# Performance work log

Hardware: AMD Instinct MI355X
Metric: run time of the kernel (lower is better)

## Reference

```python
import math
import jax, jax.numpy as jnp
from jax import lax
import numpy as np

D_MODEL = 1024
BATCH = 8
SEQ = 4096
DEPTH = 4

GRID_W = 64
CTX_LEN = 256
EPS = 1e-6

MLA_HEADS = 4
MLA_Q_LORA = 256
MLA_KV_LORA = 128
MLA_NOPE = 128
MLA_ROPE = 64
MLA_V = 128
MLA_WIDTH = MLA_HEADS * MLA_V
MLA_SCALE = (MLA_NOPE + MLA_ROPE) ** -0.5
ROPE_BASE = 10000.0
Q_BLOCK = 128

CM_GROUPS = 4
CM_WIDTH = 256
CM_GROUP_DIM = CM_WIDTH // CM_GROUPS
CM_CHUNK = 128

SSD_WIDTH = 256
SSD_HEAD_DIM = 64
SSD_HEADS = SSD_WIDTH // SSD_HEAD_DIM
SSD_GROUPS = 2
SSD_STATE = 128
SSD_CONV = 3
SSD_CHUNK = 128
SSD_CONV_DIM = SSD_WIDTH + 2 * SSD_GROUPS * SSD_STATE

MIX_WIDTH = MLA_WIDTH + CM_WIDTH + SSD_WIDTH
D_FF = 4 * D_MODEL

IN_PARTS = [MLA_Q_LORA, MLA_KV_LORA, MLA_ROPE, 2 * CM_WIDTH, SSD_WIDTH, SSD_CONV_DIM, 2 * SSD_HEADS]
IN_WIDTH = sum(IN_PARTS)
IN_SPLIT_IDX = [int(i) for i in np.cumsum(IN_PARTS)[:-1]]


def rmsnorm(x, g):
    xf = x.astype(jnp.float32)
    y = xf * lax.rsqrt(jnp.mean(xf * xf, axis=-1, keepdims=True) + EPS)
    return (y * g.astype(jnp.float32)).astype(x.dtype)


def layernorm(x, g):
    xf = x.astype(jnp.float32)
    mu = jnp.mean(xf, axis=-1, keepdims=True)
    var = jnp.mean(jnp.square(xf - mu), axis=-1, keepdims=True)
    return ((xf - mu) * lax.rsqrt(var + EPS) * g.astype(jnp.float32)).astype(x.dtype)


def modulate(h, shift, scale):
    return h * (1 + scale) + shift


def split_projection(p):
    return jnp.split(p, IN_SPLIT_IDX, axis=-1)


def axial_rope_angles(n_tokens):
    rows_n = n_tokens // GRID_W
    row = jnp.repeat(jnp.arange(rows_n, dtype=jnp.float32), GRID_W)
    col = jnp.tile(jnp.arange(GRID_W, dtype=jnp.float32), rows_n)
    axis_dim = MLA_ROPE // 2
    inv_freq = ROPE_BASE ** (-jnp.arange(0, axis_dim, 2, dtype=jnp.float32) / axis_dim)
    return row[:, None] * inv_freq, col[:, None] * inv_freq


def rotate_half(x, ang):
    x1, x2 = jnp.split(x, 2, axis=-1)
    cos = jnp.cos(ang)[None, :, None, :].astype(x.dtype)
    sin = jnp.sin(ang)[None, :, None, :].astype(x.dtype)
    return jnp.concatenate([x1 * cos - x2 * sin, x1 * sin + x2 * cos], axis=-1)


def apply_axial_rope(x, ang_row, ang_col):
    xr, xc = jnp.split(x, 2, axis=-1)
    return jnp.concatenate([rotate_half(xr, ang_row), rotate_half(xc, ang_col)], axis=-1)


def mla_q(x_q, g_q, w_uq):
    b, l, _ = x_q.shape
    q = (rmsnorm(x_q, g_q) @ w_uq).reshape(b, l, MLA_HEADS, MLA_NOPE + MLA_ROPE)
    return q[..., :MLA_NOPE], q[..., MLA_NOPE:]


def mla_kv(x_kv, x_kr, g_kv, w_ukv):
    b, l, _ = x_kv.shape
    kv = (rmsnorm(x_kv, g_kv) @ w_ukv).reshape(b, l, MLA_HEADS, MLA_NOPE + MLA_V)
    return kv[..., :MLA_NOPE], x_kr[:, :, None, :], kv[..., MLA_NOPE:]


def join_heads(nope, rope):
    rope = jnp.broadcast_to(rope, nope.shape[:-1] + (MLA_ROPE,))
    return jnp.concatenate([nope, rope], axis=-1)


def softmax_attend(q, k, v):
    s = jnp.einsum('bqhd,bkhd->bhqk', q, k).astype(jnp.float32) * MLA_SCALE
    p = jax.nn.softmax(s, axis=-1).astype(v.dtype)
    return jnp.einsum('bhqk,bkhd->bqhd', p, v)


def blocked_attention(q, k, v):
    b, l, h, d = q.shape
    nb = l // Q_BLOCK
    qb = q.reshape(b, nb, Q_BLOCK, h, d).transpose(1, 0, 2, 3, 4)
    o = lax.map(lambda blk: softmax_attend(blk, k, v), qb)
    return o.transpose(1, 0, 2, 3, 4).reshape(b, l, h * v.shape[-1])


def chunk_token_mlp(x_cm, g_norm, w_s, b_s):
    b, l, _ = x_cm.shape
    u, v = jnp.split(jax.nn.gelu(x_cm), 2, axis=-1)
    v = layernorm(v, g_norm).reshape(b, l // CM_CHUNK, CM_CHUNK, CM_GROUPS, CM_GROUP_DIM)
    v = jnp.einsum('gts,bcsgd->bctgd', w_s, v) + b_s.T[:, :, None]
    return u * v.reshape(b, l, CM_WIDTH)


def depthwise_conv(x, w, bias):
    ch = x.shape[-1]
    y = lax.conv_general_dilated(x, w[:, None, :], window_strides=(1,),
                                 padding=[(SSD_CONV // 2, SSD_CONV // 2)],
                                 dimension_numbers=('NWC', 'WIO', 'NWC'),
                                 feature_group_count=ch)
    return y + bias


def segsum(a):
    t = a.shape[-1]
    x = jnp.broadcast_to(a[..., None], a.shape + (t,))
    x = jnp.where(jnp.tril(jnp.ones((t, t), dtype=bool), -1), x, 0.0)
    xs = jnp.cumsum(x, axis=-2)
    return jnp.where(jnp.tril(jnp.ones((t, t), dtype=bool), 0), xs, -jnp.inf)


def ssd_chunked_scan(x, a, bm, cm, init_state, want_y):
    b, l, h, p = x.shape
    nc = l // SSD_CHUNK
    x = x.reshape(b, nc, SSD_CHUNK, h, p)
    bm = bm.reshape(b, nc, SSD_CHUNK, h, -1)
    cm = cm.reshape(b, nc, SSD_CHUNK, h, -1)
    a = a.reshape(b, nc, SSD_CHUNK, h).transpose(0, 3, 1, 2)
    a_cum = jnp.cumsum(a, axis=-1)
    decay_to_end = jnp.exp(a_cum[..., -1:] - a_cum).transpose(0, 2, 3, 1)[..., None]
    chunk_states = jnp.einsum('bclhn,bclhp->bchpn', bm * decay_to_end, x)
    states = jnp.concatenate([init_state[:, None], chunk_states], axis=1)
    chunk_decay = jnp.exp(segsum(jnp.pad(a_cum[..., -1], ((0, 0), (0, 0), (1, 0)))))
    states = jnp.einsum('bhzc,bchpn->bzhpn', chunk_decay, states)
    final_state = states[:, -1]
    if not want_y:
        return None, final_state
    scores = jnp.einsum('bclhn,bcshn->bhcls', cm, bm) * jnp.exp(segsum(a))
    y_diag = jnp.einsum('bhcls,bcshp->bclhp', scores, x)
    decay_from_start = jnp.exp(a_cum).transpose(0, 2, 3, 1)[..., None]
    y_off = jnp.einsum('bclhn,bchpn->bclhp', cm * decay_from_start, states[:, :-1])
    return (y_diag + y_off).reshape(b, l, h, p), final_state


def flip_seq(t, rev):
    return jnp.flip(t, axis=1) if rev else t


def ssd_mixer(z, xbc, dt_raw, conv_w, conv_b, dt_bias, a_log, d_skip, g_norm, init_states, want_y):
    b, l, _ = xbc.shape
    f32 = jnp.float32
    xbc = jax.nn.silu(depthwise_conv(xbc, conv_w, conv_b)).astype(f32)
    xs, bm, cm = jnp.split(xbc, [SSD_WIDTH, SSD_WIDTH + SSD_GROUPS * SSD_STATE], axis=-1)
    xs = xs.reshape(b, l, SSD_HEADS, SSD_HEAD_DIM)
    rep = SSD_HEADS // SSD_GROUPS
    bm = jnp.repeat(bm.reshape(b, l, SSD_GROUPS, SSD_STATE), rep, axis=2)
    cm = jnp.repeat(cm.reshape(b, l, SSD_GROUPS, SSD_STATE), rep, axis=2)
    dt = jax.nn.softplus(dt_raw.astype(f32).reshape(b, l, 2, SSD_HEADS) + dt_bias.astype(f32))
    a = -jnp.exp(a_log.astype(f32))
    d = d_skip.astype(f32)
    ys, finals = [], []
    for direction in range(2):
        rev = direction == 1
        dt_d = flip_seq(dt[:, :, direction], rev)
        x_d = flip_seq(xs, rev)
        y_d, fin = ssd_chunked_scan(x_d * dt_d[..., None], dt_d * a[direction],
                                    flip_seq(bm, rev), flip_seq(cm, rev),
                                    init_states[direction].astype(f32), want_y)
        finals.append(fin)
        if want_y:
            ys.append(flip_seq(y_d, rev) + d[direction][:, None] * xs)
    final_states = jnp.stack(finals)
    if not want_y:
        return None, final_states
    y = (ys[0] + ys[1]).reshape(b, l, SSD_WIDTH).astype(z.dtype)
    return rmsnorm(y * jax.nn.silu(z), g_norm), final_states


def sq_relu_mlp(h, w1, w2):
    return jnp.square(jax.nn.relu(h @ w1)) @ w2


def setup_inputs(seed: int = 0) -> dict:
    key = jax.random.key(seed)
    ks = jax.random.split(key, 32)
    f32 = jnp.float32

    def nrm(k, shape, scale):
        return jax.random.normal(k, shape, f32) * scale

    def gain(k, shape):
        return 1.0 + 0.05 * jax.random.normal(k, shape, f32)

    dt0 = jnp.exp(jax.random.uniform(ks[20], (DEPTH, 2, SSD_HEADS), f32, math.log(1e-3), math.log(1e-1)))
    return {
        'x': nrm(ks[0], (BATCH, SEQ, D_MODEL), 1.0),
        'c': nrm(ks[1], (BATCH, D_MODEL), 1.0),
        'ctx': nrm(ks[2], (BATCH, CTX_LEN, D_MODEL), 1.0),
        'c_ctx': nrm(ks[3], (D_MODEL,), 1.0),
        'w_ada': nrm(ks[4], (DEPTH, D_MODEL, 6 * D_MODEL), 0.5 * D_MODEL ** -0.5),
        'b_ada': nrm(ks[5], (DEPTH, 6 * D_MODEL), 0.02),
        'g_pre_mix': gain(ks[6], (DEPTH, D_MODEL)),
        'g_post_mix': gain(ks[7], (DEPTH, D_MODEL)),
        'g_pre_ff': gain(ks[8], (DEPTH, D_MODEL)),
        'g_post_ff': gain(ks[9], (DEPTH, D_MODEL)),
        'w_in': nrm(ks[10], (DEPTH, D_MODEL, IN_WIDTH), D_MODEL ** -0.5),
        'g_q': gain(ks[11], (DEPTH, MLA_Q_LORA)),
        'w_uq': nrm(ks[12], (DEPTH, MLA_Q_LORA, MLA_HEADS * (MLA_NOPE + MLA_ROPE)), MLA_Q_LORA ** -0.5),
        'g_kv': gain(ks[13], (DEPTH, MLA_KV_LORA)),
        'w_ukv': nrm(ks[14], (DEPTH, MLA_KV_LORA, MLA_HEADS * (MLA_NOPE + MLA_V)), MLA_KV_LORA ** -0.5),
        'cm_norm_g': gain(ks[15], (DEPTH, CM_WIDTH)),
        'cm_w_s': nrm(ks[16], (DEPTH, CM_GROUPS, CM_CHUNK, CM_CHUNK), CM_CHUNK ** -0.5),
        'cm_b_s': 1.0 + nrm(ks[17], (DEPTH, CM_GROUPS, CM_CHUNK), 0.02),
        'ssd_conv_w': nrm(ks[18], (DEPTH, SSD_CONV, SSD_CONV_DIM), SSD_CONV ** -0.5),
        'ssd_conv_b': nrm(ks[19], (DEPTH, SSD_CONV_DIM), 0.02),
        'ssd_dt_bias': dt0 + jnp.log(-jnp.expm1(-dt0)),
        'ssd_a_log': jnp.log(jax.random.uniform(ks[21], (DEPTH, 2, SSD_HEADS), f32, 1.0, 16.0)),
        'ssd_d': gain(ks[22], (DEPTH, 2, SSD_HEADS)),
        'ssd_norm_g': gain(ks[23], (DEPTH, SSD_WIDTH)),
        'w_out': nrm(ks[24], (DEPTH, MIX_WIDTH, D_MODEL), MIX_WIDTH ** -0.5),
        'w_ff1': nrm(ks[25], (DEPTH, D_MODEL, D_FF), D_MODEL ** -0.5),
        'w_ff2': nrm(ks[26], (DEPTH, D_FF, D_MODEL), D_FF ** -0.5),
    }


def reference(x, c, ctx, c_ctx, w_ada, b_ada, g_pre_mix, g_post_mix, g_pre_ff, g_post_ff,
              w_in, g_q, w_uq, g_kv, w_ukv, cm_norm_g, cm_w_s, cm_b_s,
              ssd_conv_w, ssd_conv_b, ssd_dt_bias, ssd_a_log, ssd_d, ssd_norm_g,
              w_out, w_ff1, w_ff2):
    b, n_lat, _ = x.shape
    n_ctx = ctx.shape[1]
    ang_row, ang_col = axial_rope_angles(n_lat)
# ... rest of the reference not shown
```

## Files before the change

### kernel.hip

```cpp
#include <hip/hip_runtime.h>
#include <hip/hip_cooperative_groups.h>
#include <cstdio>
namespace cg = cooperative_groups;

#define DI __device__ __forceinline__
typedef unsigned short u16;
using bf16x8 = __attribute__((ext_vector_type(8))) short;
using s16x4 = __attribute__((ext_vector_type(4))) short;
using f32x16 = __attribute__((ext_vector_type(16))) float;
using u32x4 = __attribute__((ext_vector_type(4))) unsigned;
using u32x2 = __attribute__((ext_vector_type(2))) unsigned;
using f32x4 = __attribute__((ext_vector_type(4))) float;
typedef __bf16 bf2_t __attribute__((ext_vector_type(2)));
typedef float f2_t __attribute__((ext_vector_type(2)));
#define MFMA(a, b, c) __builtin_amdgcn_mfma_f32_32x32x16_bf16((a), (b), (c), 0, 0, 0)

constexpr int NB = 8, SEQ = 4096, CTX = 256, SP = 4352, T = NB * SP, D = 1024, DFF = 4096;
constexpr int NIN = 1992, NINP = 2048, NCH = 34, DEPTH = 4;
constexpr int NTHR = 512;
constexpr int VT = 256;
constexpr int VSMEM = 75 * 1024;
constexpr int SMEM_BYTES = 2 * VSMEM;
constexpr float EPS = 1e-6f;

// ... 4 lines not shown
  float* out;
  u16 *wt_in, *wt_uq, *wt_ukv, *wt_out, *wt_ff1, *wt_ff2, *wsb;
  float *mod, *ropetab, *atot, *xctx;
  u16 *P, *Q, *Kn, *Kr, *Vt, *Hd;
  u16* Y;
  float* dtraw;
  u16* H;
  float* CS;
  u16* F;
  float* ytmp;
  int* cnt;
};

DI int ltid() { int t = threadIdx.x; asm volatile("" : "+v"(t)); return t; }
DI int lbid() { int t = blockIdx.x; asm volatile("" : "+s"(t)); return t; }
DI int crow(int e, int h) { return (e & 3) + 8 * (e >> 2) + 4 * h; }
DI unsigned pack2(float a, float b) {
  f2_t v = {a, b};
  bf2_t r = __builtin_convertvector(v, bf2_t);
  return __builtin_bit_cast(unsigned, r);
}
DI u16 f2bf(float a) { return (u16)(pack2(a, 0.f) & 0xffffu); }
DI float bf2f(u16 v) { return __uint_as_float(((unsigned)v) << 16); }
DI float bflo(unsigned w) { return __uint_as_float(w << 16); }
DI float bfhi(unsigned w) { return __uint_as_float(w & 0xffff0000u); }
DI bf16x8 pack8(float a0, float a1, float a2, float a3, float a4, float a5, float a6, float a7) {
  u32x4 u;
  u.x = pack2(a0, a1); u.y = pack2(a2, a3); u.z = pack2(a4, a5); u.w = pack2(a6, a7);
  return __builtin_bit_cast(bf16x8, u);
}
// ... 39 lines not shown
  _Pragma("unroll") for (int i = 0; i < 4; ++i) {                            \
    ra[i] = *(const u32x4*)(ga + (size_t)(64 * i) * lda + (kt_) * 64);       \
    rb[i] = *(const u32x4*)(gb + (size_t)(64 * i) * ldb + (kt_) * 64);       \
  }
#define SWRITE(st_)                                                          \
  _Pragma("unroll") for (int i = 0; i < 4; ++i) {                            \
    *(u32x4*)((st_) + wofs + 64 * i * LS) = ra[i];                           \
    *(u32x4*)((st_) + 256 * LS + wofs + 64 * i * LS) = rb[i];                \
  }
#define FREAD(dst_, st_, kk_)                                                                      \
  _Pragma("unroll") for (int i = 0; i < 4; ++i) af[dst_][i] = *(const bf16x8*)((st_) + aofs + i * 32 * LS + (kk_) * 16); \
  _Pragma("unroll") for (int j = 0; j < 2; ++j) bfr[dst_][j] = *(const bf16x8*)((st_) + bofs + j * 32 * LS + (kk_) * 16);
#define MMAS(src_)                                                           \
  _Pragma("unroll") for (int i = 0; i < 4; ++i)                              \
  _Pragma("unroll") for (int j = 0; j < 2; ++j) acc[i][j] = MFMA(bfr[src_][j], af[src_][i], acc[i][j]);
  const int nk = K >> 6;
  bf16x8 af[2][4], bfr[2][2];
  GLOAD(0);
  __syncthreads();
  SWRITE(base);
  if (nk > 1) { GLOAD(1); }
  __syncthreads();
  FREAD(0, base, 0);
  for (int kt = 0; kt < nk; ++kt) {
    u16* cur = base + (kt & 1) * STAGE;
    u16* nxt = base + ((kt + 1) & 1) * STAGE;
    FREAD(1, cur, 1);
    if (kt + 1 < nk) { SWRITE(nxt); }
    MMAS(0);
    __builtin_amdgcn_sched_barrier(0);
    if (kt + 2 < nk) { GLOAD(kt + 2); }
    FREAD(0, cur, 2);
    MMAS(1);
    __builtin_amdgcn_sched_barrier(0);
    FREAD(1, cur, 3);
    MMAS(0);
    __builtin_amdgcn_sched_barrier(0);
    __syncthreads();
    if (kt + 1 < nk) { FREAD(0, nxt, 0); }
    MMAS(1);
    __builtin_amdgcn_sched_barrier(0);
  }
#undef GLOAD
#undef SWRITE
#undef FREAD
#undef MMAS
#pragma unroll
  for (int i = 0; i < 4; ++i)
#pragma unroll
    for (int j = 0; j < 2; ++j) elem(m0 + wm * 128 + i * 32, n0 + wn * 64 + j * 32, acc[i][j], r, h);
  u16* stg = base + wid * (128 * 72);
  if (HAS_T && useT(wn)) {
#pragma unroll
    for (int i = 0; i < 4; ++i)
#pragma unroll
      for (int j = 0; j < 2; ++j)
#pragma unroll
// ... 183 lines not shown
        w.y = pack2(h2, h3);
        *(u32x2*)(p.H + (size_t)row * D + col) = w;
      }
    }
}

DI void ew_phase(const Params& p, int layer, int kind) {
  const int tid = ltid(), lane = tid & 63, wid = __builtin_amdgcn_readfirstlane(tid >> 6);
  for (int rg = lbid(); rg < T / 8; rg += gridDim.x) ew_row(p, layer, kind, rg * 8 + wid, lane);
}

constexpr int CNT_STRIDE = 160;
DI void tile_done(int* cnt, int tm) {
  asm volatile("s_waitcnt vmcnt(0)" ::: "memory");
  __syncthreads();
  if (ltid() == 0) __hip_atomic_fetch_add(cnt + tm, 1, __ATOMIC_RELEASE, __HIP_MEMORY_SCOPE_AGENT);
}
template <class ConvF>
DI void ew_consume(const Params& p, int* cnt, int need, int layer, int kind, bool skip_ctx, int nconv, ConvF conv,
                   char* smem) {
  int* sh = (int*)(smem + SMEM_BYTES - 16);
  const int tid = ltid(), lane = tid & 63, wid = __builtin_amdgcn_readfirstlane(tid >> 6);
  for (;;) {
    __syncthreads();
    if (tid == 0) *sh = __hip_atomic_fetch_add(cnt + 136, 1, __ATOMIC_RELAXED, __HIP_MEMORY_SCOPE_AGENT);
    __syncthreads();
    const int q = *sh;
    if (q >= nconv + 544) break;
    if (q < nconv) { conv(q); continue; }
    const int c = q - nconv, mseq = c >> 2, j = mseq >> 3, bb = mseq & 7, tm = bb * 17 + j;
    if (skip_ctx && j == 16) continue;
// ... 12 lines not shown
  const int per = ncols / 2;
  const u16* ptr = base + (size_t)(m0 + row) * ld + half * per;
  float ss = 0.f;
  for (int i = 0; i < per; i += 8) {
    u32x4 v = *(const u32x4*)(ptr + i);
#pragma unroll
    for (int e = 0; e < 8; ++e) {
      float f = uw(v, e);
      ss += f * f;
    }
  }
  ss += __shfl_xor(ss, 1);
  if (half == 0) rs[row] = rsqrtf(ss / (float)ncols + EPS);
}

DI void qkv_tasks(const Params& p, char* smem) {
  float* rs = (float*)(smem + 2 * 2 * 256 * 72 * 2);
  const int MT = T / 256;
  auto noT = [](int, int, u32x4) {};
  auto neverT = [](int) { return false; };
  for (int t = lbid(); t < MT * 3; t += gridDim.x) {
    const int tm = t / 3, tn = t % 3, m0 = tm * 256;
    __syncthreads();
    row_rstd(p.P, NINP, 256, m0, rs);
    const bool lat = (m0 % SP) < SEQ;
    const int s0 = m0 % SP;
    gemm_tile<false>(
        p.P, NINP, p.wt_uq, 256, 256, m0, tn * 256, smem,
        [&](int mb, int nb, f32x16& acc, int r, int h) {
          const int rowl = mb - m0 + r;
          const float sc = rs[rowl];
#pragma unroll
          for (int e = 0; e < 16; ++e) acc[e] *= sc;
          const int cb = nb % 192;
          if (lat && cb >= 128) {
            const int s = s0 + rowl;
            const int pos = (cb == 128) ? (s >> 6) : (s & 63);
#pragma unroll
            for (int e = 0; e < 8; ++e) {
              const int j = crow(e, h);
              const float cs = p.ropetab[2 * (pos * 16 + j)], sn = p.ropetab[2 * (pos * 16 + j) + 1];
              const float x1 = acc[e], x2 = acc[e + 8];
              acc[e] = x1 * cs - x2 * sn;
              acc[e + 8] = x1 * sn + x2 * cs;
            }
          }
        },
        [&](int row, int col, u32x4 v) { *(u32x4*)(p.Q + (size_t)row * 768 + col) = v; }, noT, neverT);
  }
  for (int t = lbid(); t < MT * 4; t += gridDim.x) {
    const int tm = t / 4, tn = t % 4, m0 = tm * 256;
    const int b = m0 / SP, s0 = m0 % SP;
    const bool lat = s0 < SEQ;
    __syncthreads();
    row_rstd(p.P + 256, NINP, 128, m0, rs);
    if (tn == 0) {
      for (int idx = ltid(); idx < 256 * 32; idx += NTHR) {
        const int rowl = idx >> 5, q = idx & 31, blk = q >> 4, j = q & 15;
        const u16* src = p.P + (size_t)(m0 + rowl) * NINP + 384 + blk * 32 + j;
        float x1 = bf2f(src[0]), x2 = bf2f(src[16]);
        float o1 = x1, o2 = x2;
        if (lat) {
          const int s = s0 + rowl;
          const int pos = blk == 0 ? (s >> 6) : (s & 63);
          const float cs = p.ropetab[2 * (pos * 16 + j)], sn = p.ropetab[2 * (pos * 16 + j) + 1];
// ... 8 lines not shown
    const int n0 = tn * 256;
    u16* vbase = p.Vt + (size_t)(b * 4 + tn) * 128 * SP + s0;
    gemm_tile<true>(
        p.P + 256, NINP, p.wt_ukv, 128, 128, m0, n0, smem,
        [&](int mb, int nb, f32x16& acc, int r, int h) {
          const float sc = rs[mb - m0 + r];
#pragma unroll
          for (int e = 0; e < 16; ++e) acc[e] *= sc;
        },
        [&](int row, int col, u32x4 v) { *(u32x4*)(p.Kn + (size_t)row * 512 + tn * 128 + (col - n0)) = v; },
        [&](int col, int row, u32x4 v) { *(u32x4*)(vbase + (size_t)(col - n0 - 128) * SP + (row - m0)) = v; },
        [](int wn) { return wn >= 2; });
  }
}

DI void cm_tasks(const Params& p, int layer, char* smem) {
  const int ftid = ltid(), vb = ftid >> 8, tid = ftid & 255;
  u16* vnT = (u16*)(smem + vb * VSMEM);
  const int lane = tid & 63, wid = tid >> 6, r = lane & 31, h = lane >> 5;
  const float* gn = p.cm_norm_g + layer * 256;
  const float* bs = p.cm_b_s + layer * 512;
  for (int t0 = lbid() * 2; t0 < NB * NCH; t0 += gridDim.x * 2) {
    const int task = t0 + vb;
    const int row0 = task * 128;
    __syncthreads();
#pragma unroll 4
    for (int i = 0; i < 32; ++i) {
      const int s = wid * 32 + i;
      const u16* src = p.P + (size_t)(row0 + s) * NINP + 704;
      float v[4];
      float sum = 0.f;
#pragma unroll
      for (int q = 0; q < 4; ++q) {
        v[q] = gelu_f(bf2f(src[lane + 64 * q]));
        sum += v[q];
      }
      const float mean = wave_sum(sum) * (1.f / 256.f);
// ... 50 lines not shown
  c.ba = *(const f32x4*)(cb); c.bb = *(const f32x4*)(cb + 4);
  return c;
}
DI float convw_get(const f32x4& a, const f32x4& b, int e) { return e < 4 ? a[e & 3] : b[e & 3]; }
DI void conv8(const Params& p, const ConvW& c, int row, int ch, bool hasPrev, bool hasNext, float out[8]) {
  const u16* base = p.P + (size_t)row * NINP + 1216 + ch;
  u32x4 cur = *(const u32x4*)base;
  u32x4 prv = *(const u32x4*)(base - (hasPrev ? NINP : 0));
  u32x4 nxt = *(const u32x4*)(base + (hasNext ? NINP : 0));
  const float mp = hasPrev ? 1.f : 0.f, mn = hasNext ? 1.f : 0.f;
#pragma unroll
  for (int e = 0; e < 8; ++e) {
    float y = convw_get(c.w0a, c.w0b, e) * (mp * uw(prv, e)) + convw_get(c.w1a, c.w1b, e) * uw(cur, e) +
              convw_get(c.w2a, c.w2b, e) * (mn * uw(nxt, e)) + convw_get(c.ba, c.bb, e);
    out[e] = silu_f(y);
  }
}

DI void ssd_dt_arrays(const Params& p, int layer, int row0, int hh, int t, float* arr) {
  float* dt0 = arr;
  float* dt1 = arr + 128;
  float* c0 = arr + 256;
  float* s1 = arr + 384;
  float* a0 = arr + 512;
  float* a1 = arr + 640;
  const float d0 = softplus_f(p.dtraw[(size_t)(row0 + t) * 8 + hh] + p.dt_bias[layer * 8 + hh]);
  const float d1 = softplus_f(p.dtraw[(size_t)(row0 + t) * 8 + 4 + hh] + p.dt_bias[layer * 8 + 4 + hh]);
  dt0[t] = d0;
  dt1[t] = d1;
  a0[t] = -d0 * __expf(p.a_log[layer * 8 + hh]);
// ... 12 lines not shown
  float* s1 = arr + 384;
  const float* a0 = arr + 512;
  const float* a1 = arr + 640;
  const int lane = t & 63, w = t >> 6;
  const float x0 = a0[t], o0 = a0[t ^ 64], x1 = a1[t], o1 = a1[t ^ 64];
  const float tot_o0 = wave_sum(o0), tot_o1 = wave_sum(o1), tot_x1 = wave_sum(x1);
  float p0 = wave_incl_prefix(x0, lane);
  float p1 = wave_incl_prefix(x1, lane);
  if (w == 1) p0 += tot_o0;
  float sf = tot_x1 - p1 + x1;
  if (w == 0) sf += tot_o1;
  c0[t] = p0;
  s1[t] = sf;
}

DI void ssd_s1_tasks(const Params& p, int layer, char* smem) {
  const int ftid = ltid(), vb = ftid >> 8, tid = ftid & 255;
  u16* xsT0 = (u16*)(smem + vb * VSMEM);
  u16* xsT1 = xsT0 + 64 * 136;
  u16* BT = xsT1 + 64 * 136;
  float* arr = (float*)(BT + 128 * 136);
  float* w0 = arr + 768;
  float* w1 = w0 + 128;
  const int lane = tid & 63, wid = tid >> 6, r = lane & 31, h = lane >> 5;
  for (int t0 = lbid() * 2; t0 < NB * NCH * 4; t0 += gridDim.x * 2) {
    const int task = t0 + vb;
    const int hh = task & 3, bc = task >> 2, c = bc % NCH, b = bc / NCH;
    const int g = hh >> 1;
    const int row0 = bc * 128;
    const bool cPrev = (c != 0 && c != 32), cNext = (c != 31 && c != 33);
    __syncthreads();
    if (tid < 128) ssd_dt_arrays(p, layer, row0, hh, tid, arr);
    __syncthreads();
    if (tid < 128) ssd_cum_arrays(tid, arr);
    __syncthreads();
    if (tid < 128) {
      const float* dt0 = arr;
      const float* dt1 = arr + 128;
      const float* c0 = arr + 256;
      const float* s1 = arr + 384;
      w0[tid] = __expf(c0[127] - c0[tid]) * dt0[tid];
      w1[tid] = __expf(s1[0] - s1[tid]) * dt1[tid];
      if (tid == 0) {
        p.atot[((size_t)bc * 2 + 0) * 4 + hh] = c0[127];
        p.atot[((size_t)bc * 2 + 1) * 4 + hh] = s1[0];
      }
    }
    __syncthreads();
    const ConvW cwx = load_convw(p, layer, hh * 64 + (tid & 7) * 8);
#pragma unroll 4
    for (int i = 0; i < 4; ++i) {
      const int id = tid + VT * i, t = id >> 3, cp = id & 7;
      float v[8];
      conv8(p, cwx, row0 + t, hh * 64 + cp * 8, cPrev || t > 0, cNext || t < 127, v);
      const float f0 = w0[t], f1 = w1[t];
#pragma unroll
      for (int e = 0; e < 8; ++e) {
        xsT0[(cp * 8 + e) * 136 + t] = f2bf(v[e] * f0);
        xsT1[(cp * 8 + e) * 136 + t] = f2bf(v[e] * f1);
      }
    }
    const ConvW cwb = load_convw(p, layer, 256 + g * 128 + (tid & 15) * 8);
#pragma unroll 4
    for (int i = 0; i < 8; ++i) {
      const int id = tid + VT * i, t = id >> 4, cp = id & 15;
      float v[8];
      conv8(p, cwb, row0 + t, 256 + g * 128 + cp * 8, cPrev || t > 0, cNext || t < 127, v);
#pragma unroll
      for (int e = 0; e < 8; ++e) BT[(cp * 8 + e) * 136 + t] = f2bf(v[e]);
    }
    __syncthreads();
#pragma unroll
    for (int d = 0; d < 2; ++d) {
      const u16* xsT = d ? xsT1 : xsT0;
#pragma unroll
      for (int pb = 0; pb < 2; ++pb) {
        f32x16 acc;
#pragma unroll
        for (int e = 0; e < 16; ++e) acc[e] = 0.f;
#pragma unroll
        for (int kk = 0; kk < 8; ++kk) {
          bf16x8 a = *(const bf16x8*)(xsT + (pb * 32 + r) * 136 + kk * 16 + h * 8);
          bf16x8 bb = *(const bf16x8*)(BT + (wid * 32 + r) * 136 + kk * 16 + h * 8);
          acc = MFMA(a, bb, acc);
        }
// ... 79 lines not shown
#pragma unroll
    for (int i = 0; i < 2; ++i)
#pragma unroll
      for (int e = 0; e < 16; ++e) y[i][e] = 0.f;
#pragma unroll 1
    for (int sb = 0; sb < 4; ++sb) {
      f32x16 gt;
#pragma unroll
      for (int e = 0; e < 16; ++e) gt[e] = 0.f;
#pragma unroll
      for (int kk = 0; kk < 8; ++kk) {
        bf16x8 a = *(const bf16x8*)(Bg + (sb * 32 + r) * 136 + kk * 16 + h * 8);
        gt = MFMA(a, cf[kk], gt);
      }
      f32x16 wv;
#pragma unroll
      for (int e = 0; e < 16; ++e) {
        const int s = sb * 32 + crow(e, h);
        const float a0 = (l >= s) ? (c0l - ah[256 + s]) : -1e30f;
        const float a1 = (l <= s) ? (s1l - ah[384 + s]) : -1e30f;
        const float f = __expf(a0) * ah[s] + __expf(a1) * ah[128 + s];
        wv[e] = gt[e] * f;
      }
      bf16x8 wp0 = pack8(wv[0], wv[1], wv[2], wv[3], wv[4], wv[5], wv[6], wv[7]);
      bf16x8 wp1 = pack8(wv[8], wv[9], wv[10], wv[11], wv[12], wv[13], wv[14], wv[15]);
#pragma unroll
      for (int pb = 0; pb < 2; ++pb) {
        const u16* xrow = xsT + (hd2 * 64 + pb * 32 + r) * 136 + sb * 32 + 4 * h;
        s16x4 lo0 = *(const s16x4*)(xrow), hi0 = *(const s16x4*)(xrow + 8);
        s16x4 lo1 = *(const s16x4*)(xrow + 16), hi1 = *(const s16x4*)(xrow + 24);
        bf16x8 a0 = __builtin_shufflevector(lo0, hi0, 0, 1, 2, 3, 4, 5, 6, 7);
        bf16x8 a1 = __builtin_shufflevector(lo1, hi1, 0, 1, 2, 3, 4, 5, 6, 7);
        y[pb] = MFMA(a0, wp0, y[pb]);
        y[pb] = MFMA(a1, wp1, y[pb]);
      }
    }
#pragma unroll 1
// ... 53 lines not shown
    const float rstd = rsqrtf(ss * (1.f / 256.f) + EPS);
    const float* gn = p.ssd_norm_g + layer * 256;
#pragma unroll 4
    for (int i = 0; i < 32; ++i) {
      const int ch0 = (i >> 2) * 32 + 8 * (i & 3) + 4 * h;
      f32x4 v = *(const f32x4*)(p.ytmp + (size_t)(row0 + l) * 256 + ch0);
      f32x4 gv = *(const f32x4*)(gn + ch0);
      u32x2 w;
      w.x = pack2(v.x * rstd * gv.x, v.y * rstd * gv.y);
      w.y = pack2(v.z * rstd * gv.z, v.w * rstd * gv.w);
      *(u32x2*)(p.H + (size_t)(row0 + l) * D + 768 + ch0) = w;
    }
  }
}

DI void attn_qk(const u16* Ks, const bf16x8 (&qf)[1], const u16* qs, f32x16 (&st)[2], int r, int h) {
#pragma unroll
  for (int kb = 0; kb < 2; ++kb)
#pragma unroll
    for (int e = 0; e < 16; ++e) st[kb][e] = 0.f;
  const u16* kp = Ks + r * 200 + h * 8;
#pragma unroll
  for (int kk = 0; kk < 12; ++kk) {
    bf16x8 k0 = *(const bf16x8*)(kp + kk * 16);
    bf16x8 k1 = *(const bf16x8*)(kp + 32 * 200 + kk * 16);
    bf16x8 q;
    if (kk < 1) q = qf[kk];
    else q = *(const bf16x8*)(qs + (kk - 1) * 512);
    st[0] = MFMA(k0, q, st[0]);
    st[1] = MFMA(k1, q, st[1]);
  }
}
DI void attn_softmax(f32x16 (&st)[2], f32x16 (&o)[4], bf16x8 (&pf)[4], float& m_run, float& l_run, float sc) {
  float mx = st[0][0];
#pragma unroll
  for (int kb = 0; kb < 2; ++kb)
#pragma unroll
    for (int e = 0; e < 16; ++e) mx = fmaxf(mx, st[kb][e]);
  mx = fmaxf(mx, __shfl_xor(mx, 32));
  const float m_new = fmaxf(m_run, mx * sc);
  const float alpha = __builtin_amdgcn_exp2f(m_run - m_new);
  m_run = m_new;
  float ls = 0.f;
#pragma unroll
  for (int kb = 0; kb < 2; ++kb)
#pragma unroll
    for (int e = 0; e < 16; ++e) {
      float pv = __builtin_amdgcn_exp2f(fmaf(st[kb][e], sc, -m_new));
      ls += pv;
      st[kb][e] = pv;
    }
  l_run = l_run * alpha + ls;
#pragma unroll
  for (int i = 0; i < 4; ++i)
#pragma unroll
    for (int e = 0; e < 16; ++e) o[i][e] *= alpha;
#pragma unroll
  for (int ks = 0; ks < 4; ++ks) {
    const int kb = ks >> 1, s2 = ks & 1;
    pf[ks] = pack8(st[kb][8 * s2], st[kb][8 * s2 + 1], st[kb][8 * s2 + 2], st[kb][8 * s2 + 3], st[kb][8 * s2 + 4],
                   st[kb][8 * s2 + 5], st[kb][8 * s2 + 6], st[kb][8 * s2 + 7]);
  }
}
DI void attn_pv(const u16* Vs, const bf16x8 (&pf)[4], f32x16 (&o)[4], int r, int h) {
#pragma unroll
  for (int ks = 0; ks < 4; ++ks) {
#pragma unroll
    for (int db = 0; db < 4; ++db) {
      const u16* vr = Vs + (db * 32 + r) * 68 + ks * 16 + 4 * h;
      s16x4 lo = *(const s16x4*)vr, hi = *(const s16x4*)(vr + 8);
      bf16x8 a = __builtin_shufflevector(lo, hi, 0, 1, 2, 3, 4, 5, 6, 7);
// ... 8 lines not shown
  const int tid = ltid(), lane = tid & 63, wid = __builtin_amdgcn_readfirstlane(tid >> 6), r = lane & 31, h = lane >> 5;
  const bool late = wid >= 4;
  u16* qs = Vs0 + 2 * 128 * 68 + wid * (11 * 512) + lane * 8;
  const float sc = 0.07216878364870322f * 1.4426950408889634f;
  for (int task = lbid(); task < NB * 4 * 17; task += gridDim.x) {
    int b, hd, qt;
    if (task < 512) {
      qt = task & 15; hd = (task >> 4) & 3; b = task >> 6;
    } else {
      const int t2 = task - 512;
      qt = 16; hd = t2 & 3; b = t2 >> 2;
    }
    const int koff = (qt < 16) ? 0 : SEQ;
    const int nkt = ((qt < 16) ? SP : CTX) / 64;
    const int qrow = b * SP + qt * 256 + wid * 32 + r;
    bf16x8 qf[1];
#pragma unroll
    for (int kk = 0; kk < 1; ++kk) qf[kk] = *(const bf16x8*)(p.Q + (size_t)qrow * 768 + hd * 192 + kk * 16 + h * 8);
#pragma unroll
    for (int kk = 1; kk < 12; ++kk)
      *(bf16x8*)(qs + (kk - 1) * 512) = *(const bf16x8*)(p.Q + (size_t)qrow * 768 + hd * 192 + kk * 16 + h * 8);
    f32x16 o[4];
#pragma unroll
    for (int i = 0; i < 4; ++i)
#pragma unroll
      for (int e = 0; e < 16; ++e) o[i][e] = 0.f;
    bf16x8 pf[4];
#pragma unroll
    for (int i = 0; i < 4; ++i)
#pragma unroll
      for (int e = 0; e < 8; ++e) pf[i][e] = 0;
    float m_run = -1e30f, l_run = 0.f;
    u32x4 kn[2], kr[1], vv[2];
    const u16* knb = p.Kn + ((size_t)(b * SP + koff) + (tid >> 4)) * 512 + hd * 128 + (tid & 15) * 8;
    const u16* krb = p.Kr + ((size_t)(b * SP + koff) + (tid >> 3)) * 64 + (tid & 7) * 8;
    const u16* vb = p.Vt + ((size_t)(b * 4 + hd) * 128 + (tid >> 3)) * SP + koff + (tid & 7) * 8;
// ... 36 lines not shown
    const float ltot = l_run + __shfl_xor(l_run, 32);
    const float inv = 1.f / ltot;
    u16* orow = p.H + (size_t)qrow * D + hd * 128;
#pragma unroll
    for (int db = 0; db < 4; ++db)
#pragma unroll
      for (int q4 = 0; q4 < 4; ++q4) {
        u32x2 w;
        w.x = pack2(o[db][4 * q4] * inv, o[db][4 * q4 + 1] * inv);
        w.y = pack2(o[db][4 * q4 + 2] * inv, o[db][4 * q4 + 3] * inv);
        *(u32x2*)(orow + db * 32 + 8 * q4 + 4 * h) = w;
      }
  }
}

constexpr int NPHASE = 2 + DEPTH * 7;

DI void conv_item_ffn(const Params& p, int layer, int q, char* smem) {
#pragma unroll 1
  for (int u = 0; u < 8; ++u) {
    const int tile = q * 8 + u;
    if (tile < 1024) conv_tile(p.w_ff1 + (size_t)layer * D * DFF, D, DFF, p.wt_ff1, nullptr, tile >> 6, tile & 63, smem);
    else conv_tile(p.w_ff2 + (size_t)layer * DFF * D, DFF, D, p.wt_ff2, nullptr, (tile - 1024) >> 4, (tile - 1024) & 15, smem);
  }
}
DI void conv_item_mix(const Params& p, int layer, int q, char* smem) {
#pragma unroll 1
  for (int u = 0; u < 8; ++u) {
    int tile = q * 8 + u;
    if (tile < 512) { conv_tile(p.w_in + (size_t)layer * D * NIN, D, NIN, p.wt_in, nullptr, tile >> 5, tile & 31, smem); continue; }
    tile -= 512;
// ... 5 lines not shown
    tile -= 256;
    for (int i = ltid(); i < 4096; i += NTHR) p.wsb[tile * 4096 + i] = f2bf(p.cm_w_s[(size_t)layer * 65536 + tile * 4096 + i]);
  }
}

DI void run_phase(const Params& p, int ph, char* smem) {
  if (ph == 0) { prologue_phase(p, smem); return; }
  const int MT = T / 256;
  auto noT = [](int, int, u32x4) {};
  auto neverT = [](int) { return false; };
  if (ph == 1) {
    ew_phase(p, 0, 0);
    for (int q = lbid(); q < 108; q += gridDim.x) conv_item_mix(p, 0, q, smem);
    return;
  }
  const int layer = (ph - 2) / 7, sub = (ph - 2) % 7;
  const bool last = layer == DEPTH - 1;
  switch (sub) {
    case 0: {
      for (int it = 0;; ++it) {
        const int t = xcd_tile(it, MT * 8);
        if (t < 0) break;
        const int tm = t >> 3, tn = t & 7;
        gemm_tile<false>(
            p.H, D, p.wt_in, D, D, tm * 256, tn * 256, smem,
            [&](int mb, int nb, f32x16& acc, int r, int h) {
              if (nb == 1984) {
                f32x4 v = {acc[0], acc[1], acc[2], acc[3]};
                *(f32x4*)(p.dtraw + (size_t)(mb + r) * 8 + 4 * h) = v;
              }
            },
            [&](int row, int col, u32x4 v) { *(u32x4*)(p.P + (size_t)row * NINP + col) = v; }, noT, neverT);
      }
    } break;
    case 1: {
      qkv_tasks(p, smem);
      cm_tasks(p, layer, smem);
      ssd_s1_tasks(p, layer, smem);
    } break;
    case 2: ssd_scan_phase(p); break;
    case 3: {
      attn_tasks(p, smem);
      ssd_s3_tasks(p, layer, smem);
    } break;
    case 4: {
      int* cnt = p.cnt + (2 * layer) * CNT_STRIDE;
      for (int it = 0;; ++it) {
        const int t = xcd_tile(it, MT * 4, last ? 4 : 0);
        if (t < 0) break;
        const int tm = t >> 2, tn = t & 3;
        gemm_tile<false>(
            p.H, D, p.wt_out, D, D, tm * 256, tn * 256, smem, [](int, int, f32x16&, int, int) {},
            [&](int row, int col, u32x4 v) { *(u32x4*)(p.Y + (size_t)row * D + col) = v; }, noT, neverT);
        tile_done(cnt, tm);
      }
      ew_consume(p, cnt, 4, layer, 1, last, 256, [&](int q) { conv_item_ffn(p, layer, q, smem); }, smem);
    } break;
    case 5: {
      for (int it = 0;; ++it) {
        const int t = xcd_tile(it, MT * 16, last ? 16 : 0);
        if (t < 0) break;
        const int tm = t >> 4, tn = t & 15;
        gemm_tile<false>(
            p.H, D, p.wt_ff1, D, D, tm * 256, tn * 256, smem,
            [](int, int, f32x16& acc, int, int) {
#pragma unroll
              for (int e = 0; e < 16; ++e) {
                float v = fmaxf(acc[e], 0.f);
                acc[e] = v * v;
              }
            },
            [&](int row, int col, u32x4 v) { *(u32x4*)(p.Hd + (size_t)row * DFF + col) = v; }, noT, neverT);
      }
    } break;
    case 6: {
      int* cnt = p.cnt + (2 * layer + 1) * CNT_STRIDE;
      for (int it = 0;; ++it) {
        const int t = xcd_tile(it, MT * 4, last ? 4 : 0);
        if (t < 0) break;
        const int tm = t >> 2, tn = t & 3;
        gemm_tile<false>(
            p.Hd, DFF, p.wt_ff2, DFF, DFF, tm * 256, tn * 256, smem, [](int, int, f32x16&, int, int) {},
            [&](int row, int col, u32x4 v) { *(u32x4*)(p.F + (size_t)row * D + col) = v; }, noT, neverT);
        tile_done(cnt, tm);
      }
      if (last) ew_consume(p, cnt, 4, DEPTH, 2, true, 0, [](int) {}, smem);
      else ew_consume(p, cnt, 4, layer + 1, 0, false, 108, [&](int q) { conv_item_mix(p, layer + 1, q, smem); }, smem);
    } break;
  }
}

__global__ void __launch_bounds__(NTHR, 2) mega_kernel(Params p, int ph_begin, int ph_end) {
  extern __shared__ __attribute__((aligned(16))) char smem[];
  cg::grid_group grid = cg::this_grid();
  for (int ph = ph_begin; ph < ph_end; ++ph) {
    run_phase(p, ph, smem);
    if (ph + 1 < ph_end) grid.sync();
  }
// ... 27 lines not shown
  p.Hd = (u16*)r1;
  p.Y = (u16*)r1;
  {
    size_t o2 = 0;
    p.P = (u16*)(r1 + o2); o2 += (size_t)T * NINP * 2;
    p.Q = (u16*)(r1 + o2); o2 += (size_t)T * 768 * 2;
    p.Kn = (u16*)(r1 + o2); o2 += (size_t)T * 512 * 2;
    p.Kr = (u16*)(r1 + o2); o2 += (size_t)T * 64 * 2;
    p.Vt = (u16*)(r1 + o2); o2 += (size_t)NB * 4 * 128 * SP * 2;
    p.dtraw = (float*)(r1 + o2); o2 += (size_t)T * 8 * 4;
  }
  p.H = (u16*)take((size_t)T * D * 2);
  p.CS = (float*)take((size_t)NB * NCH * 2 * 4 * 8192 * 4);
  p.F = (u16*)p.CS;
  p.ytmp = (float*)take((size_t)T * 256 * 4);
  p.cnt = (int*)take((size_t)2 * DEPTH * CNT_STRIDE * 4);
  if (off > ws_size) {
    fprintf(stderr, "workspace too small: need %zu have %zu\n", off, ws_size);
    return;
  }
  static int grid_blocks = 0;
  if (!grid_blocks) {
    int dev = 0, cus = 0, per_cu = 0;
    hipGetDevice(&dev);
    hipDeviceGetAttribute(&cus, hipDeviceAttributeMultiprocessorCount, dev);
    hipFuncSetAttribute((const void*)mega_kernel, hipFuncAttributeMaxDynamicSharedMemorySize, SMEM_BYTES);
    hipOccupancyMaxActiveBlocksPerMultiprocessor(&per_cu, mega_kernel, NTHR, SMEM_BYTES);
    if (per_cu < 1) per_cu = 1;
    if (per_cu > 1) per_cu = 1;
    grid_blocks = cus * per_cu;
  }
  hipMemsetAsync(p.cnt, 0, (size_t)2 * DEPTH * CNT_STRIDE * 4, stream);
  int pb = 0, pe = NPHASE;
  void* args[] = {&p, &pb, &pe};
  hipError_t e = hipLaunchCooperativeKernel((void*)mega_kernel, dim3(grid_blocks), dim3(NTHR), args, SMEM_BYTES, stream);
  if (e != hipSuccess) fprintf(stderr, "cooperative launch failed: %s (grid %d)\n", hipGetErrorString(e), grid_blocks);
}
```

Measured before the change: 9.024 ms.

## Overlap FFN GEMMs via tile counters, dynamic task queue, and scheduling tweaks

Fuses the FF1 and FF2 phases into one, using per-row-tile counters so FF2 tiles start once their Hd rows are ready instead of waiting on a grid barrier. It also replaces the static split of the qkv/cm/ssd tasks with an atomic work queue, adds sched_group_barrier interleaving in the GEMM main loop, and uses write-through stores for outputs that are consumed across CUs. Further changes restructure the SSD conv staging and the decay-weight computation, keep more of Q in registers in attention, and skip the output rescale when alpha is 1 across the wave. Relaxing the release on tile_done relies on the explicit vmcnt wait and the sc0 sc1 stores for visibility, which is a memory-ordering risk.

After: 8.576 ms. -5.0%, faster.

```diff
diff --git a/kernel.hip b/kernel.hip
--- a/kernel.hip
+++ b/kernel.hip
@@ -42,6 +42,7 @@
 
 DI int ltid() { int t = threadIdx.x; asm volatile("" : "+v"(t)); return t; }
 DI int lbid() { int t = blockIdx.x; asm volatile("" : "+s"(t)); return t; }
+DI void st_wt(void* ptr, u32x4 v) { asm volatile("global_store_dwordx4 %0, %1, off sc0 sc1" ::"v"(ptr), "v"(v) : "memory"); }
 DI int crow(int e, int h) { return (e & 3) + 8 * (e >> 2) + 4 * h; }
 DI unsigned pack2(float a, float b) {
   f2_t v = {a, b};
@@ -111,6 +112,14 @@
 #define MMAS(src_)                                                           \
   _Pragma("unroll") for (int i = 0; i < 4; ++i)                              \
   _Pragma("unroll") for (int j = 0; j < 2; ++j) acc[i][j] = MFMA(bfr[src_][j], af[src_][i], acc[i][j]);
+#define ILV()                                                                   \
+  __builtin_amdgcn_sched_group_barrier(0x008, 2, 0);                            \
+  __builtin_amdgcn_sched_group_barrier(0x100, 2, 0);                            \
+  __builtin_amdgcn_sched_group_barrier(0x008, 2, 0);                            \
+  __builtin_amdgcn_sched_group_barrier(0x100, 2, 0);                            \
+  __builtin_amdgcn_sched_group_barrier(0x008, 2, 0);                            \
+  __builtin_amdgcn_sched_group_barrier(0x100, 2, 0);                            \
+  __builtin_amdgcn_sched_group_barrier(0x008, 2, 0);
   const int nk = K >> 6;
   bf16x8 af[2][4], bfr[2][2];
   GLOAD(0);
@@ -125,19 +134,29 @@
     FREAD(1, cur, 1);
     if (kt + 1 < nk) { SWRITE(nxt); }
     MMAS(0);
+#pragma unroll
+    for (int z = 0; z < 7; ++z) {
+      __builtin_amdgcn_sched_group_barrier(0x008, 1, 0);
+      __builtin_amdgcn_sched_group_barrier(0x080, 2, 0);
+    }
+    __builtin_amdgcn_sched_group_barrier(0x008, 1, 0);
     __builtin_amdgcn_sched_barrier(0);
     if (kt + 2 < nk) { GLOAD(kt + 2); }
     FREAD(0, cur, 2);
     MMAS(1);
+    ILV();
     __builtin_amdgcn_sched_barrier(0);
     FREAD(1, cur, 3);
     MMAS(0);
+    ILV();
     __builtin_amdgcn_sched_barrier(0);
     __syncthreads();
     if (kt + 1 < nk) { FREAD(0, nxt, 0); }
     MMAS(1);
+    ILV();
     __builtin_amdgcn_sched_barrier(0);
   }
+#undef ILV
 #undef GLOAD
 #undef SWRITE
 #undef FREAD
@@ -351,7 +370,7 @@
 DI void tile_done(int* cnt, int tm) {
   asm volatile("s_waitcnt vmcnt(0)" ::: "memory");
   __syncthreads();
-  if (ltid() == 0) __hip_atomic_fetch_add(cnt + tm, 1, __ATOMIC_RELEASE, __HIP_MEMORY_SCOPE_AGENT);
+  if (ltid() == 0) __hip_atomic_fetch_add(cnt + tm, 1, __ATOMIC_RELAXED, __HIP_MEMORY_SCOPE_AGENT);
 }
 template <class ConvF>
 DI void ew_consume(const Params& p, int* cnt, int need, int layer, int kind, bool skip_ctx, int nconv, ConvF conv,
@@ -394,12 +413,12 @@
   if (half == 0) rs[row] = rsqrtf(ss / (float)ncols + EPS);
 }
 
-DI void qkv_tasks(const Params& p, char* smem) {
+DI void qkv_tasks(const Params& p, char* smem, int qb, int qe, int kb_, int ke, int stp) {
   float* rs = (float*)(smem + 2 * 2 * 256 * 72 * 2);
   const int MT = T / 256;
   auto noT = [](int, int, u32x4) {};
   auto neverT = [](int) { return false; };
-  for (int t = lbid(); t < MT * 3; t += gridDim.x) {
+  for (int t = qb; t < qe; t += stp) {
     const int tm = t / 3, tn = t % 3, m0 = tm * 256;
     __syncthreads();
     row_rstd(p.P, NINP, 256, m0, rs);
@@ -428,7 +447,7 @@
         },
         [&](int row, int col, u32x4 v) { *(u32x4*)(p.Q + (size_t)row * 768 + col) = v; }, noT, neverT);
   }
-  for (int t = lbid(); t < MT * 4; t += gridDim.x) {
+  for (int t = kb_; t < ke; t += stp) {
     const int tm = t / 4, tn = t % 4, m0 = tm * 256;
     const int b = m0 / SP, s0 = m0 % SP;
     const bool lat = s0 < SEQ;
@@ -467,13 +486,13 @@
   }
 }
 
-DI void cm_tasks(const Params& p, int layer, char* smem) {
+DI void cm_tasks(const Params& p, int layer, char* smem, int tb, int te, int stp) {
   const int ftid = ltid(), vb = ftid >> 8, tid = ftid & 255;
   u16* vnT = (u16*)(smem + vb * VSMEM);
   const int lane = tid & 63, wid = tid >> 6, r = lane & 31, h = lane >> 5;
   const float* gn = p.cm_norm_g + layer * 256;
   const float* bs = p.cm_b_s + layer * 512;
-  for (int t0 = lbid() * 2; t0 < NB * NCH; t0 += gridDim.x * 2) {
+  for (int t0 = tb; t0 < te; t0 += stp) {
     const int task = t0 + vb;
     const int row0 = task * 128;
     __syncthreads();
@@ -554,6 +573,32 @@
     float y = convw_get(c.w0a, c.w0b, e) * (mp * uw(prv, e)) + convw_get(c.w1a, c.w1b, e) * uw(cur, e) +
               convw_get(c.w2a, c.w2b, e) * (mn * uw(nxt, e)) + convw_get(c.ba, c.bb, e);
     out[e] = silu_f(y);
+  }
+}
+
+template <int RPT, class F>
+DI void conv_stage(const Params& p, int layer, int row0, int chbase, int cp, int tb, bool cPrev, bool cNext, F emit) {
+  const ConvW c = load_convw(p, layer, chbase + cp * 8);
+  const int r0 = tb * RPT;
+  const bool hp = cPrev || r0 > 0, hn = cNext || (r0 + RPT) < 128;
+  const u16* base = p.P + (size_t)(row0 + r0) * NINP + 1216 + chbase + cp * 8;
+  u32x4 raw[RPT + 2];
+  raw[0] = *(const u32x4*)(base - (hp ? NINP : 0));
+#pragma unroll
+  for (int k = 0; k < RPT; ++k) raw[k + 1] = *(const u32x4*)(base + (size_t)k * NINP);
+  raw[RPT + 1] = *(const u32x4*)(base + (size_t)(hn ? RPT : RPT - 1) * NINP);
+  const float mp = hp ? 1.f : 0.f, mn = hn ? 1.f : 0.f;
+#pragma unroll
+  for (int i = 0; i < RPT; ++i) {
+    const float fp = (i == 0) ? mp : 1.f, fn = (i == RPT - 1) ? mn : 1.f;
+    float v[8];
+#pragma unroll
+    for (int e = 0; e < 8; ++e) {
+      float y = convw_get(c.w0a, c.w0b, e) * (fp * uw(raw[i], e)) + convw_get(c.w1a, c.w1b, e) * uw(raw[i + 1], e) +
+                convw_get(c.w2a, c.w2b, e) * (fn * uw(raw[i + 2], e)) + convw_get(c.ba, c.bb, e);
+      v[e] = silu_f(y);
+    }
+    emit(r0 + i, v);
   }
 }
 
@@ -596,7 +641,7 @@
   s1[t] = sf;
 }
 
-DI void ssd_s1_tasks(const Params& p, int layer, char* smem) {
+DI void ssd_s1_tasks(const Params& p, int layer, char* smem, int tb, int te, int stp) {
   const int ftid = ltid(), vb = ftid >> 8, tid = ftid & 255;
   u16* xsT0 = (u16*)(smem + vb * VSMEM);
   u16* xsT1 = xsT0 + 64 * 136;
@@ -605,7 +650,7 @@
   float* w0 = arr + 768;
   float* w1 = w0 + 128;
   const int lane = tid & 63, wid = tid >> 6, r = lane & 31, h = lane >> 5;
-  for (int t0 = lbid() * 2; t0 < NB * NCH * 4; t0 += gridDim.x * 2) {
+  for (int t0 = tb; t0 < te; t0 += stp) {
     const int task = t0 + vb;
     const int hh = task & 3, bc = task >> 2, c = bc % NCH, b = bc / NCH;
     const int g = hh >> 1;
@@ -629,28 +674,20 @@
       }
     }
     __syncthreads();
-    const ConvW cwx = load_convw(p, layer, hh * 64 + (tid & 7) * 8);
-#pragma unroll 4
-    for (int i = 0; i < 4; ++i) {
-      const int id = tid + VT * i, t = id >> 3, cp = id & 7;
-      float v[8];
-      conv8(p, cwx, row0 + t, hh * 64 + cp * 8, cPrev || t > 0, cNext || t < 127, v);
+    conv_stage<4>(p, layer, row0, hh * 64, tid & 7, tid >> 3, cPrev, cNext, [&](int t, const float (&v)[8]) {
       const float f0 = w0[t], f1 = w1[t];
+      const int cp = tid & 7;
 #pragma unroll
       for (int e = 0; e < 8; ++e) {
         xsT0[(cp * 8 + e) * 136 + t] = f2bf(v[e] * f0);
         xsT1[(cp * 8 + e) * 136 + t] = f2bf(v[e] * f1);
       }
-    }
-    const ConvW cwb = load_convw(p, layer, 256 + g * 128 + (tid & 15) * 8);
-#pragma unroll 4
-    for (int i = 0; i < 8; ++i) {
-      const int id = tid + VT * i, t = id >> 4, cp = id & 15;
-      float v[8];
-      conv8(p, cwb, row0 + t, 256 + g * 128 + cp * 8, cPrev || t > 0, cNext || t < 127, v);
+    });
+    conv_stage<8>(p, layer, row0, 256 + g * 128, tid & 15, tid >> 4, cPrev, cNext, [&](int t, const float (&v)[8]) {
+      const int cp = tid & 15;
 #pragma unroll
       for (int e = 0; e < 8; ++e) BT[(cp * 8 + e) * 136 + t] = f2bf(v[e]);
-    }
+    });
     __syncthreads();
 #pragma unroll
     for (int d = 0; d < 2; ++d) {
@@ -760,13 +797,31 @@
         gt = MFMA(a, cf[kk], gt);
       }
       f32x16 wv;
-#pragma unroll
-      for (int e = 0; e < 16; ++e) {
-        const int s = sb * 32 + crow(e, h);
-        const float a0 = (l >= s) ? (c0l - ah[256 + s]) : -1e30f;
-        const float a1 = (l <= s) ? (s1l - ah[384 + s]) : -1e30f;
-        const float f = __expf(a0) * ah[s] + __expf(a1) * ah[128 + s];
-        wv[e] = gt[e] * f;
+      if (sb != wid) {
+        const float ref = sb < wid ? c0l : s1l;
+        const float* cumv = ah + (sb < wid ? 256 : 384) + sb * 32 + 4 * h;
+        const float* dtv = ah + (sb < wid ? 0 : 128) + sb * 32 + 4 * h;
+#pragma unroll
+        for (int q4 = 0; q4 < 4; ++q4) {
+          const f32x4 cv = *(const f32x4*)(cumv + 8 * q4), dv = *(const f32x4*)(dtv + 8 * q4);
+#pragma unroll
+          for (int k = 0; k < 4; ++k) wv[4 * q4 + k] = gt[4 * q4 + k] * (__expf(ref - cv[k]) * dv[k]);
+        }
+      } else {
+#pragma unroll
+        for (int q4 = 0; q4 < 4; ++q4) {
+          const int s4 = sb * 32 + 8 * q4 + 4 * h;
+          const f32x4 c0v = *(const f32x4*)(ah + 256 + s4), d0v = *(const f32x4*)(ah + s4);
+          const f32x4 s1v = *(const f32x4*)(ah + 384 + s4), d1v = *(const f32x4*)(ah + 128 + s4);
+#pragma unroll
+          for (int k = 0; k < 4; ++k) {
+            const int s = s4 + k;
+            const float a0 = (l >= s) ? (c0l - c0v[k]) : -1e30f;
+            const float a1 = (l <= s) ? (s1l - s1v[k]) : -1e30f;
+            wv[4 * q4 + k] = gt[4 * q4 + k] * (__expf(a0) * d0v[k] + __expf(a1) * d1v[k]);
+          }
+          __builtin_amdgcn_sched_barrier(0);
+        }
       }
       bf16x8 wp0 = pack8(wv[0], wv[1], wv[2], wv[3], wv[4], wv[5], wv[6], wv[7]);
       bf16x8 wp1 = pack8(wv[8], wv[9], wv[10], wv[11], wv[12], wv[13], wv[14], wv[15]);
@@ -850,7 +905,8 @@
   }
 }
 
-DI void attn_qk(const u16* Ks, const bf16x8 (&qf)[1], const u16* qs, f32x16 (&st)[2], int r, int h) {
+constexpr int QREG = 6;
+DI void attn_qk(const u16* Ks, const bf16x8 (&qf)[QREG], const u16* qs, f32x16 (&st)[2], int r, int h) {
 #pragma unroll
   for (int kb = 0; kb < 2; ++kb)
 #pragma unroll
@@ -861,8 +917,8 @@
     bf16x8 k0 = *(const bf16x8*)(kp + kk * 16);
     bf16x8 k1 = *(const bf16x8*)(kp + 32 * 200 + kk * 16);
     bf16x8 q;
-    if (kk < 1) q = qf[kk];
-    else q = *(const bf16x8*)(qs + (kk - 1) * 512);
+    if (kk < QREG) q = qf[kk];
+    else q = *(const bf16x8*)(qs + (kk - QREG) * 512);
     st[0] = MFMA(k0, q, st[0]);
     st[1] = MFMA(k1, q, st[1]);
   }
@@ -887,10 +943,12 @@
       st[kb][e] = pv;
     }
   l_run = l_run * alpha + ls;
-#pragma unroll
-  for (int i = 0; i < 4; ++i)
-#pragma unroll
-    for (int e = 0; e < 16; ++e) o[i][e] *= alpha;
+  if (__builtin_amdgcn_ballot_w64(alpha != 1.f) != 0ull) {
+#pragma unroll
+    for (int i = 0; i < 4; ++i)
+#pragma unroll
+      for (int e = 0; e < 16; ++e) o[i][e] *= alpha;
+  }
 #pragma unroll
   for (int ks = 0; ks < 4; ++ks) {
     const int kb = ks >> 1, s2 = ks & 1;
@@ -929,12 +987,12 @@
     const int koff = (qt < 16) ? 0 : SEQ;
     const int nkt = ((qt < 16) ? SP : CTX) / 64;
     const int qrow = b * SP + qt * 256 + wid * 32 + r;
-    bf16x8 qf[1];
-#pragma unroll
-    for (int kk = 0; kk < 1; ++kk) qf[kk] = *(const bf16x8*)(p.Q + (size_t)qrow * 768 + hd * 192 + kk * 16 + h * 8);
-#pragma unroll
-    for (int kk = 1; kk < 12; ++kk)
-      *(bf16x8*)(qs + (kk - 1) * 512) = *(const bf16x8*)(p.Q + (size_t)qrow * 768 + hd * 192 + kk * 16 + h * 8);
+    bf16x8 qf[QREG];
+#pragma unroll
+    for (int kk = 0; kk < QREG; ++kk) qf[kk] = *(const bf16x8*)(p.Q + (size_t)qrow * 768 + hd * 192 + kk * 16 + h * 8);
+#pragma unroll
+    for (int kk = QREG; kk < 12; ++kk)
+      *(bf16x8*)(qs + (kk - QREG) * 512) = *(const bf16x8*)(p.Q + (size_t)qrow * 768 + hd * 192 + kk * 16 + h * 8);
     f32x16 o[4];
 #pragma unroll
     for (int i = 0; i < 4; ++i)
@@ -1001,7 +1059,7 @@
   }
 }
 
-constexpr int NPHASE = 2 + DEPTH * 7;
+constexpr int NPHASE = 2 + DEPTH * 6;
 
 DI void conv_item_ffn(const Params& p, int layer, int q, char* smem) {
 #pragma unroll 1
@@ -1037,7 +1095,7 @@
     for (int q = lbid(); q < 108; q += gridDim.x) conv_item_mix(p, 0, q, smem);
     return;
   }
-  const int layer = (ph - 2) / 7, sub = (ph - 2) % 7;
+  const int layer = (ph - 2) / 6, sub = (ph - 2) % 6;
   const bool last = layer == DEPTH - 1;
   switch (sub) {
     case 0: {
@@ -1057,9 +1115,19 @@
       }
     } break;
     case 1: {
-      qkv_tasks(p, smem);
-      cm_tasks(p, layer, smem);
-      ssd_s1_tasks(p, layer, smem);
+      int* wq = p.cnt + (2 * DEPTH + layer) * CNT_STRIDE;
+      int* sh = (int*)(smem + SMEM_BYTES - 16);
+      for (;;) {
+        __syncthreads();
+        if (ltid() == 0) *sh = __hip_atomic_fetch_add(wq, 1, __ATOMIC_RELAXED, __HIP_MEMORY_SCOPE_AGENT);
+        __syncthreads();
+        const int q = *sh;
+        if (q >= 544 + 136 + 408 + 544) break;
+        if (q < 544) ssd_s1_tasks(p, layer, smem, 2 * q, 2 * q + 1, 2);
+        else if (q < 680) cm_tasks(p, layer, smem, 2 * (q - 544), 2 * (q - 544) + 1, 2);
+        else if (q < 1088) qkv_tasks(p, smem, q - 680, q - 679, 0, 0, 1);
+        else qkv_tasks(p, smem, 0, 0, q - 1088, q - 1087, 1);
+      }
     } break;
     case 2: ssd_scan_phase(p); break;
     case 3: {
@@ -1074,12 +1142,13 @@
         const int tm = t >> 2, tn = t & 3;
         gemm_tile<false>(
             p.H, D, p.wt_out, D, D, tm * 256, tn * 256, smem, [](int, int, f32x16&, int, int) {},
-            [&](int row, int col, u32x4 v) { *(u32x4*)(p.Y + (size_t)row * D + col) = v; }, noT, neverT);
+            [&](int row, int col, u32x4 v) { st_wt(p.Y + (size_t)row * D + col, v); }, noT, neverT);
         tile_done(cnt, tm);
       }
       ew_consume(p, cnt, 4, layer, 1, last, 256, [&](int q) { conv_item_ffn(p, layer, q, smem); }, smem);
     } break;
     case 5: {
+      int* cnt1 = p.cnt + (3 * DEPTH + layer) * CNT_STRIDE;
       for (int it = 0;; ++it) {
         const int t = xcd_tile(it, MT * 16, last ? 16 : 0);
         if (t < 0) break;
@@ -1093,18 +1162,21 @@
                 acc[e] = v * v;
               }
             },
-            [&](int row, int col, u32x4 v) { *(u32x4*)(p.Hd + (size_t)row * DFF + col) = v; }, noT, neverT);
-      }
-    } break;
-    case 6: {
+            [&](int row, int col, u32x4 v) { st_wt(p.Hd + (size_t)row * DFF + col, v); }, noT, neverT);
+        tile_done(cnt1, tm);
+      }
       int* cnt = p.cnt + (2 * layer + 1) * CNT_STRIDE;
       for (int it = 0;; ++it) {
         const int t = xcd_tile(it, MT * 4, last ? 4 : 0);
         if (t < 0) break;
         const int tm = t >> 2, tn = t & 3;
+        if (ltid() == 0) {
+          while (__hip_atomic_load(cnt1 + tm, __ATOMIC_ACQUIRE, __HIP_MEMORY_SCOPE_AGENT) < 16) __builtin_amdgcn_s_sleep(4);
+        }
+        __syncthreads();
         gemm_tile<false>(
             p.Hd, DFF, p.wt_ff2, DFF, DFF, tm * 256, tn * 256, smem, [](int, int, f32x16&, int, int) {},
-            [&](int row, int col, u32x4 v) { *(u32x4*)(p.F + (size_t)row * D + col) = v; }, noT, neverT);
+            [&](int row, int col, u32x4 v) { st_wt(p.F + (size_t)row * D + col, v); }, noT, neverT);
         tile_done(cnt, tm);
       }
       if (last) ew_consume(p, cnt, 4, DEPTH, 2, true, 0, [](int) {}, smem);
@@ -1162,7 +1234,7 @@
   p.CS = (float*)take((size_t)NB * NCH * 2 * 4 * 8192 * 4);
   p.F = (u16*)p.CS;
   p.ytmp = (float*)take((size_t)T * 256 * 4);
-  p.cnt = (int*)take((size_t)2 * DEPTH * CNT_STRIDE * 4);
+  p.cnt = (int*)take((size_t)4 * DEPTH * CNT_STRIDE * 4);
   if (off > ws_size) {
     fprintf(stderr, "workspace too small: need %zu have %zu\n", off, ws_size);
     return;
@@ -1178,7 +1250,7 @@
     if (per_cu > 1) per_cu = 1;
     grid_blocks = cus * per_cu;
   }
-  hipMemsetAsync(p.cnt, 0, (size_t)2 * DEPTH * CNT_STRIDE * 4, stream);
+  hipMemsetAsync(p.cnt, 0, (size_t)4 * DEPTH * CNT_STRIDE * 4, stream);
   int pb = 0, pe = NPHASE;
   void* args[] = {&p, &pb, &pe};
   hipError_t e = hipLaunchCooperativeKernel((void*)mega_kernel, dim3(grid_blocks), dim3(NTHR), args, SMEM_BYTES, stream);
```
